# Kernel tuning notes

Hardware: AMD Instinct MI355X
Metric: run time of the kernel (lower is better)

The kernel has to match this reference:

```python
"""Hybrid conditioned decoder trunk: 4 layers, each with a parallel-head-group token mixer
(windowed stick-breaking attention | multi-scale causal pooling | chunked causal spatial-gating MLP)
followed by a dense SwiGLU FFN. Both sub-layers are adaLN-modulated by a per-sequence
conditioning vector c.

Inputs:  x (BATCH, SEQ, D_MODEL) float32, c (BATCH, D_MODEL) float32, stacked per-layer params.
Output:  (BATCH, SEQ, D_MODEL) float32.
"""
import jax, jax.numpy as jnp
from jax import lax
import numpy as np

D_MODEL = 1024
BATCH = 8
SEQ = 8192
DEPTH = 4

HEAD_DIM = 64
SB_WIDTH = D_MODEL // 2
SB_HEADS = SB_WIDTH // HEAD_DIM
Q_BLOCK = 128
SB_WINDOW = 512
KV_SPAN = SB_WINDOW + Q_BLOCK
POOL_WIDTH = D_MODEL // 4
POOL_WINDOWS = (2, 4, 8, 16)
POOL_GROUPS = len(POOL_WINDOWS)
POOL_GROUP_DIM = POOL_WIDTH // POOL_GROUPS
SG_WIDTH = D_MODEL // 4
SG_HEADS = 4
SG_HEAD_DIM = SG_WIDTH // SG_HEADS
CHUNK = 128
MIX_WIDTH = SB_WIDTH + POOL_WIDTH + SG_WIDTH
IN_WIDTH = 3 * SB_WIDTH + POOL_WIDTH + 2 * SG_WIDTH
SPLITS = tuple(int(i) for i in np.cumsum([SB_WIDTH, SB_WIDTH, SB_WIDTH, POOL_WIDTH, SG_WIDTH]))
D_FF = -(-8 * D_MODEL // (3 * 256)) * 256
N_MOD = 6
EPS = 1e-6


def rmsnorm(x, g):
    xf = x.astype(jnp.float32)
    y = xf * lax.rsqrt(jnp.mean(xf * xf, axis=-1, keepdims=True) + EPS)
    return (y * g.astype(jnp.float32)).astype(x.dtype)


def layernorm(x, g):
    xf = x.astype(jnp.float32)
    mu = jnp.mean(xf, axis=-1, keepdims=True)
    var = jnp.mean(jnp.square(xf - mu), axis=-1, keepdims=True)
    return ((xf - mu) * lax.rsqrt(var + EPS) * g.astype(jnp.float32)).astype(x.dtype)


def stick_breaking_attention(q, k, v):
    b, s, h, d = q.shape
    nb = s // Q_BLOCK
    qb = q.reshape(b, nb, Q_BLOCK, h, d).transpose(1, 0, 2, 3, 4)
    pad = ((0, 0), (SB_WINDOW, 0), (0, 0), (0, 0))
    kp = jnp.pad(k.astype(jnp.float32), pad)
    vp = jnp.pad(v.astype(jnp.float32), pad)
    scale = d ** -0.5

    def one_block(args):
        q_blk, i = args
        start = i * Q_BLOCK
        k_blk = lax.dynamic_slice_in_dim(kp, start, KV_SPAN, axis=1)
        v_blk = lax.dynamic_slice_in_dim(vp, start, KV_SPAN, axis=1)
        q_pos = i * Q_BLOCK + jnp.arange(Q_BLOCK)
        key_pos = i * Q_BLOCK - SB_WINDOW + jnp.arange(KV_SPAN)
        valid = ((key_pos[None, :] < q_pos[:, None])
                 & (key_pos[None, :] >= q_pos[:, None] - SB_WINDOW)
                 & (key_pos[None, :] >= 0))
        z = jnp.einsum('bqhd,bkhd->bhqk', q_blk.astype(jnp.float32), k_blk) * scale
        log_rest = jnp.where(valid, jax.nn.log_sigmoid(-z), 0.0)
        later = lax.cumsum(log_rest, axis=3, reverse=True) - log_rest
        w = jnp.where(valid, jnp.exp(log_rest + z + later), 0.0)
        return jnp.einsum('bhqk,bkhd->bqhd', w, v_blk)

    out = lax.map(one_block, (qb, jnp.arange(nb)))
    return out.transpose(1, 0, 2, 3, 4).reshape(b, s, h * d).astype(q.dtype)


def multiscale_pool(p, w_pool, pool_scale):
    b, s, _ = p.shape
    pg = p.astype(jnp.float32).reshape(b, s, POOL_GROUPS, POOL_GROUP_DIM)
    maxw = max(POOL_WINDOWS)
    csp = jnp.pad(jnp.cumsum(pg, axis=1), ((0, 0), (maxw, 0), (0, 0), (0, 0)))
    pos = jnp.arange(s)
    outs = []
    for g, w in enumerate(POOL_WINDOWS):
        window_sum = csp[:, maxw:, g] - csp[:, maxw - w:maxw - w + s, g]
        count = jnp.minimum(pos + 1, w).astype(jnp.float32)[None, :, None]
        outs.append(window_sum / count - pg[:, :, g])
    pooled = jnp.stack(outs, axis=2)
    mixed = jnp.einsum('bsgc,gce->bsge', pooled, w_pool.astype(jnp.float32))
    return (mixed.reshape(b, s, POOL_WIDTH) * pool_scale).astype(p.dtype)


def chunked_spatial_gating(u, vg, sg_norm, w_s, b_s):
    b, s, _ = u.shape
    n = s // CHUNK
    u = jax.nn.gelu(u)
    vn = layernorm(jax.nn.gelu(vg), sg_norm)
    vh = vn.reshape(b, n, CHUNK, SG_HEADS, SG_HEAD_DIM)
    causal = jnp.tril(jnp.ones((CHUNK, CHUNK), dtype=bool))
    ws = jnp.where(causal[None], w_s, 0.0)
    mixed = jnp.einsum('hts,bnshd->bnthd', ws, vh) + b_s.T[None, None, :, :, None]
    return u * mixed.reshape(b, s, SG_WIDTH)


def setup_inputs(seed: int = 0) -> dict:
    key = jax.random.key(seed)
    ks = jax.random.split(key, 20)
    f32 = jnp.float32
    nrm = lambda k, shape, s: jax.random.normal(k, shape, f32) * s
    return {
        'x': nrm(ks[0], (BATCH, SEQ, D_MODEL), 1.0),
        'c': nrm(ks[1], (BATCH, D_MODEL), 1.0),
        'w_ada': nrm(ks[2], (DEPTH, D_MODEL, N_MOD * D_MODEL), 0.5 * D_MODEL ** -0.5),
        'b_ada': nrm(ks[3], (DEPTH, N_MOD * D_MODEL), 0.02),
        'norm_mix_in': 1.0 + nrm(ks[4], (DEPTH, D_MODEL), 0.02),
        'w_in': nrm(ks[5], (DEPTH, D_MODEL, IN_WIDTH), D_MODEL ** -0.5),
        'w_pool': nrm(ks[6], (DEPTH, POOL_GROUPS, POOL_GROUP_DIM, POOL_GROUP_DIM), POOL_GROUP_DIM ** -0.5),
        'pool_scale': 1.0 + nrm(ks[7], (DEPTH, POOL_WIDTH), 0.1),
        'sg_norm': 1.0 + nrm(ks[8], (DEPTH, SG_WIDTH), 0.02),
        'w_s': nrm(ks[9], (DEPTH, SG_HEADS, CHUNK, CHUNK), CHUNK ** -0.5),
        'b_s': 1.0 + nrm(ks[10], (DEPTH, SG_HEADS, CHUNK), 0.02),
        'mix_norm': 1.0 + nrm(ks[11], (DEPTH, MIX_WIDTH), 0.02),
        'w_out': nrm(ks[12], (DEPTH, MIX_WIDTH, D_MODEL), MIX_WIDTH ** -0.5),
        'norm_ffn_in': 1.0 + nrm(ks[13], (DEPTH, D_MODEL), 0.02),
        'w_gate_up': nrm(ks[14], (DEPTH, D_MODEL, 2 * D_FF), D_MODEL ** -0.5),
        'w_down': nrm(ks[15], (DEPTH, D_FF, D_MODEL), D_FF ** -0.5),
        'final_norm': 1.0 + nrm(ks[16], (D_MODEL,), 0.02),
    }


def reference(x, c, w_ada, b_ada, norm_mix_in, w_in, w_pool, pool_scale, sg_norm, w_s, b_s,
              mix_norm, w_out, norm_ffn_in, w_gate_up, w_down, final_norm):
    b, s, _ = x.shape
    c_act = jax.nn.silu(c)
    for l in range(DEPTH):
        mod = (c_act @ w_ada[l] + b_ada[l])[:, None, :]
        sh1, sc1, g1, sh2, sc2, g2 = jnp.split(mod, N_MOD, axis=-1)

        h = rmsnorm(x, norm_mix_in[l]) * (1.0 + sc1) + sh1
        proj = h @ w_in[l]
        q, k, v, p, u, vg = jnp.split(proj, SPLITS, axis=-1)
        a_out = stick_breaking_attention(q.reshape(b, s, SB_HEADS, HEAD_DIM),
                                         k.reshape(b, s, SB_HEADS, HEAD_DIM),
                                         v.reshape(b, s, SB_HEADS, HEAD_DIM))
        p_out = multiscale_pool(p, w_pool[l], pool_scale[l])
        g_out = chunked_spatial_gating(u, vg, sg_norm[l], w_s[l], b_s[l])
        mn = mix_norm[l]
        merged = jnp.concatenate([
            rmsnorm(a_out, mn[:SB_WIDTH]),
            rmsnorm(p_out, mn[SB_WIDTH:SB_WIDTH + POOL_WIDTH]),
            rmsnorm(g_out, mn[SB_WIDTH + POOL_WIDTH:]),
        ], axis=-1)
        x = x + g1 * (merged @ w_out[l])

        h2 = rmsnorm(x, norm_ffn_in[l]) * (1.0 + sc2) + sh2
        gate, up = jnp.split(h2 @ w_gate_up[l], 2, axis=-1)
        x = x + g2 * ((jax.nn.silu(gate) * up) @ w_down[l])
    return rmsnorm(x, final_norm)
```

## Files before the change

kernel.hip:

```cpp
#include <hip/hip_runtime.h>
#include <hip/hip_cooperative_groups.h>
#include <cstdio>
#include <cstdint>
namespace cg = cooperative_groups;
#ifndef MK_MAX_STEP
#define MK_MAX_STEP 100
#define MK_PRO_MASK 7
#endif
#ifndef MK_ONE_LAUNCH
#define MK_ONE_LAUNCH 1
#endif
__device__ __forceinline__ int opaque_tid() { int t = threadIdx.x; asm volatile("" : "+v"(t)); return t; }
__device__ __forceinline__ int opaque_bid() { int b = blockIdx.x; asm volatile("" : "+s"(b)); return b; }
namespace pg8 {
#define PG8_LAS __attribute__((address_space(3)))
typedef unsigned short bf16_t;
typedef short bf16x8 __attribute__((ext_vector_type(8)));
typedef float f32x4 __attribute__((ext_vector_type(4)));
typedef unsigned u32x4 __attribute__((ext_vector_type(4)));
constexpr int BM = 256, BK = 64, HALF = 128, HTB = HALF * BK * 2  , STAGE_BYTES = 8 * HTB, NXCD = 8, WGM = 8;

__host__ __device__ __forceinline__ int lds_byte(int r, int c) { const int st = (r >> 4) * 2 + (c >> 5), rr = r & 15, cc = c & 31, ob = rr * 64 + cc * 2; return st * 1024 + (ob ^ (((ob >> 9) & 1) << 5)); }
__host__ __device__ __forceinline__ void stage_rc(int b, int& R, int& C) { const int st = b / 1024, sb = b % 1024, swz = sb ^ (((sb >> 9) & 1) << 5); R = (st >> 1) * 16 + swz / 64; C = (st & 1) * 32 + (swz % 64) / 2; }
__host__ __device__ __forceinline__ int perm32(int rho) { const int n = rho >> 4, i = rho & 15; return 8 * (i >> 2) + 4 * n + (i & 3); }
// ... 16 lines not shown

typedef unsigned u32x2 __attribute__((ext_vector_type(2)));
typedef float f32x2 __attribute__((ext_vector_type(2)));
typedef __bf16 bf16x2_t __attribute__((ext_vector_type(2)));
__device__ __forceinline__ unsigned cvt_pk_bf16(float lo, float hi) { f32x2 v = {lo, hi}; bf16x2_t b = __builtin_convertvector(v, bf16x2_t); return __builtin_bit_cast(unsigned, b); }
__device__ __forceinline__ float fast_sigmoid(float x) { return __builtin_amdgcn_rcpf(1.0f + __builtin_amdgcn_exp2f(-1.4426950408889634f * x)); }
__device__ __forceinline__ float gelu_tanh(float x) { const float u = 0.7978845608028654f * (x + 0.044715f * x * x * x); return x * fast_sigmoid(2.0f * u); }
__device__ __forceinline__ float silu_f(float x) { return x * fast_sigmoid(x); }

struct EpiProj {
    static constexpr bool PERM = true, AFTER_DRAIN = false;
    bf16_t* O; const float* rowsq; const float* shw;
    __device__ __forceinline__ void operator()(const f32x4 (&acc)[2][2][4][2], const Unit& u, int wr, int wc, int fr, int fq) const {
        const int row0 = u.pm * BM + wr * 64 + fr, col0 = u.pn * BM + wc * 32 + 8 * fq; const bool act = u.pn >= 7;
        f32x4 bv[2][2];
#pragma unroll
        for (int bj = 0; bj < 2; ++bj)
#pragma unroll
            for (int n = 0; n < 2; ++n) bv[bj][n] = rowsq ? *(const f32x4*)(shw + (size_t)(u.pm >> 5) * 2304 + col0 + bj * HALF + 4 * n) : (f32x4){0.f, 0.f, 0.f, 0.f};
        float rsv[2][4];
#pragma unroll
        for (int ai = 0; ai < 2; ++ai)
#pragma unroll
            for (int m = 0; m < 4; ++m) rsv[ai][m] = rowsq ? rowsq[row0 + ai * HALF + m * 16] : 0.f;
#pragma unroll
        for (int ai = 0; ai < 2; ++ai)
#pragma unroll
            for (int m = 0; m < 4; ++m) { bf16_t* rowp = O + (size_t)(row0 + ai * HALF + m * 16) * 2304 + col0;
                const float rs = rowsq ? __builtin_amdgcn_rsqf(rsv[ai][m] * (1.0f / 1024.0f) + 1e-6f) : 1.0f;
#pragma unroll
                for (int bj = 0; bj < 2; ++bj) { f32x4 v0 = acc[ai][bj][m][0] * rs + bv[bj][0], v1 = acc[ai][bj][m][1] * rs + bv[bj][1];
                    if (act) { v0 = (f32x4){gelu_tanh(v0[0]), gelu_tanh(v0[1]), gelu_tanh(v0[2]), gelu_tanh(v0[3])}; v1 = (f32x4){gelu_tanh(v1[0]), gelu_tanh(v1[1]), gelu_tanh(v1[2]), gelu_tanh(v1[3])}; }
                    u32x4 w; w.x = cvt_pk_bf16(v0[0], v0[1]); w.y = cvt_pk_bf16(v0[2], v0[3]); w.z = cvt_pk_bf16(v1[0], v1[1]); w.w = cvt_pk_bf16(v1[2], v1[3]);
                    *(u32x4*)(rowp + bj * HALF) = w; } }
    }
};
struct EpiSwiglu {
    static constexpr bool PERM = true, AFTER_DRAIN = false;
    bf16_t* O; const float* rowsq; const float* shw;
    __device__ __forceinline__ void operator()(const f32x4 (&acc)[2][2][4][2], const Unit& u, int wr, int wc, int fr, int fq) const {
        const int row0 = u.pm * BM + wr * 64 + fr, col0 = u.pn * HALF + wc * 32 + 8 * fq;
        const float* sp = shw + (size_t)(u.pm >> 5) * 5632 + u.pn * BM + wc * 32 + 8 * fq;
        const f32x4 bg0 = *(const f32x4*)(sp), bg1 = *(const f32x4*)(sp + 4), bu0 = *(const f32x4*)(sp + HALF), bu1 = *(const f32x4*)(sp + HALF + 4);
        float rsv[2][4];
#pragma unroll
        for (int ai = 0; ai < 2; ++ai)
#pragma unroll
            for (int m = 0; m < 4; ++m) rsv[ai][m] = rowsq[row0 + ai * HALF + m * 16];
#pragma unroll
        for (int ai = 0; ai < 2; ++ai)
#pragma unroll
            for (int m = 0; m < 4; ++m) { bf16_t* rowp = O + (size_t)(row0 + ai * HALF + m * 16) * 2816 + col0;
                const float rs = __builtin_amdgcn_rsqf(rsv[ai][m] * (1.0f / 1024.0f) + 1e-6f);
                const f32x4 g0 = acc[ai][0][m][0] * rs + bg0, g1 = acc[ai][0][m][1] * rs + bg1, u0 = acc[ai][1][m][0] * rs + bu0, u1 = acc[ai][1][m][1] * rs + bu1;
                u32x4 w; w.x = cvt_pk_bf16(silu_f(g0[0]) * u0[0], silu_f(g0[1]) * u0[1]); w.y = cvt_pk_bf16(silu_f(g0[2]) * u0[2], silu_f(g0[3]) * u0[3]);
                w.z = cvt_pk_bf16(silu_f(g1[0]) * u1[0], silu_f(g1[1]) * u1[1]); w.w = cvt_pk_bf16(silu_f(g1[2]) * u1[2], silu_f(g1[3]) * u1[3]);
                *(u32x4*)rowp = w; }
    }
};
struct EpiRes {
    static constexpr bool PERM = false, AFTER_DRAIN = false;
    const float* xin; float* xout; const float* gate;
    bf16_t* xs; float* rowsq; const float* gst;
    __device__ __forceinline__ void operator()(f32x4 (&acc)[2][2][4][2], const Unit& u, int wr, int wc, int fr, int fq) const {
        const int col0 = u.pn * BM + wc * 32 + 4 * fq; const float* gp = gate + (size_t)(u.pm >> 5) * 6144 + col0;
        const size_t base = (size_t)(u.pm * BM + wr * 64 + fr) * 1024 + col0;
        f32x4 xb[3][4];
#define EPIRES_LOAD(G) do { _Pragma("unroll") for (int bj_ = 0; bj_ < 2; ++bj_) _Pragma("unroll") for (int n_ = 0; n_ < 2; ++n_) \
            xb[(G) % 3][bj_ * 2 + n_] = *(const f32x4*)(xin + base + (size_t)(((G) >> 2) * HALF + ((G) & 3) * 16) * 1024 + bj_ * HALF + n_ * 16); } while (0)
        EPIRES_LOAD(0); EPIRES_LOAD(1);
        f32x4 gs[2][2];
        { f32x4 gv[2][2];
#pragma unroll
          for (int bj = 0; bj < 2; ++bj)
#pragma unroll
              for (int n = 0; n < 2; ++n) { gv[bj][n] = *(const f32x4*)(gp + bj * HALF + n * 16);
                  gs[bj][n] = xs ? *(const f32x4*)(gst + (size_t)(u.pm >> 5) * 1024 + col0 + bj * HALF + n * 16) : (f32x4){0.f, 0.f, 0.f, 0.f}; }
#pragma unroll
          for (int ai = 0; ai < 2; ++ai)
#pragma unroll
              for (int bj = 0; bj < 2; ++bj)
#pragma unroll
                  for (int m = 0; m < 4; ++m)
#pragma unroll
                      for (int n = 0; n < 2; ++n) acc[ai][bj][m][n] *= gv[bj][n]; }
#pragma unroll
        for (int g = 0; g < 8; ++g) { const int ai = g >> 2, m = g & 3;
            if (g + 2 < 8) EPIRES_LOAD(g + 2);
            { const int row = u.pm * BM + ai * HALF + wr * 64 + m * 16 + fr; const size_t off = (size_t)row * 1024 + col0; float ssq = 0.f;
#pragma unroll
                for (int bj = 0; bj < 2; ++bj)
#pragma unroll
                    for (int n = 0; n < 2; ++n) { const f32x4 xv = xb[g % 3][bj * 2 + n];
                        const f32x4 o = xv + acc[ai][bj][m][n];
                        *(f32x4*)(xout + off + bj * HALF + n * 16) = o;
                        if (xs) { ssq += (o[0] * o[0] + o[1] * o[1]) + (o[2] * o[2] + o[3] * o[3]); const f32x4 y = o * gs[bj][n];
                            u32x2 w; w.x = cvt_pk_bf16(y[0], y[1]); w.y = cvt_pk_bf16(y[2], y[3]); *(u32x2*)(xs + off + bj * HALF + n * 16) = w; } }
                if (xs) { ssq += __shfl_xor(ssq, 16); ssq += __shfl_xor(ssq, 32);
                    if (fq == 0) __hip_atomic_fetch_add(rowsq + row, ssq, __ATOMIC_RELAXED, __HIP_MEMORY_SCOPE_AGENT); } } }
#undef EPIRES_LOAD
    }
};
template <class Epi, class Sched, bool ALIGN_EPI = false, bool SP2 = false>
__device__ __forceinline__ void gemm_phase(PG8_LAS unsigned char* lds, const Gemm g, const Sched& S, const Epi& E) {
    const int tid = opaque_tid(), wid = __builtin_amdgcn_readfirstlane(tid >> 6), lane = tid & 63, wr = wid >> 2, wc = wid & 3, fr = lane & 15, fq = lane >> 4;
    const int K = g.K, nt = K / BK;
    unsigned voffA[2], voffB[2];
#pragma unroll
    for (int i = 0; i < 2; ++i) { int R, C; stage_rc(tid * 16 + i * 8192, R, C); const int Rb = Epi::PERM ? ((R & ~31) + perm32(R & 31)) : R;
        voffA[i] = (unsigned)(R * K + C) * 2u; voffB[i] = (unsigned)(Rb * K + C) * 2u; }
    const size_t kstep = (size_t)(BK * 2);
    const size_t hstep = (size_t)HALF * K * 2;
    const size_t tstep = 2 * hstep;
    const unsigned ldsw = (unsigned)wid * 1024u;
    const int aoff = lds_byte(wr * 64 + fr, fq * 8), boff = lds_byte(wc * 32 + fr, fq * 8);
#define PG8_SA(b, h) (((b) * 2 + (h)) * HTB)
#define PG8_SB(b, h) ((4 + (b) * 2 + (h)) * HTB)
#define PG8_STAGE(bufoff, gbase, voff) do { _Pragma("unroll") for (int _i = 0; _i < 2; ++_i) \
        __builtin_amdgcn_global_load_lds((const unsigned*)((const char*)(gbase) + (voff)[_i]), (PG8_LAS unsigned*)(lds + (bufoff) + ldsw + _i * 8192), 16, 0, 0); } while (0)
#define PG8_LDA(dst, b, h) do { _Pragma("unroll") for (int m = 0; m < 4; ++m) _Pragma("unroll") for (int k = 0; k < 2; ++k) dst[m][k] = *(const PG8_LAS bf16x8*)(lds + PG8_SA(b, h) + aoff + m * 2048 + k * 1024); } while (0)
#define PG8_LDB(dst, b, h) do { _Pragma("unroll") for (int n = 0; n < 2; ++n) _Pragma("unroll") for (int k = 0; k < 2; ++k) dst[n][k] = *(const PG8_LAS bf16x8*)(lds + PG8_SB(b, h) + boff + n * 2048 + k * 1024); } while (0)
#define PG8_MMA(ai, bj, At, Bt) do { __builtin_amdgcn_s_setprio(1); _Pragma("unroll") for (int m = 0; m < 4; ++m) _Pragma("unroll") for (int n = 0; n < 2; ++n) _Pragma("unroll") for (int k = 0; k < 2; ++k) \
        acc[ai][bj][m][n] = __builtin_amdgcn_mfma_f32_16x16x32_bf16(Bt[n][k], At[m][k], acc[ai][bj][m][n], 0, 0, 0); __builtin_amdgcn_s_setprio(0); } while (0)
// ... 97 lines not shown
}
#define LAS __attribute__((address_space(3)))
typedef unsigned short bf16_t;
typedef short bf16x8 __attribute__((ext_vector_type(8)));
typedef short s16x4 __attribute__((ext_vector_type(4)));
typedef float f32x4 __attribute__((ext_vector_type(4)));
typedef float f32x16 __attribute__((ext_vector_type(16)));
typedef unsigned u32x4 __attribute__((ext_vector_type(4)));
typedef unsigned u32x2 __attribute__((ext_vector_type(2)));
using pg8::cvt_pk_bf16;
constexpr int NB = 8, SEQ = 8192, D = 1024, M = NB * SEQ, INW = 2304, FF = 2816, GU = 2 * FF, DEPTH = 4, NMOD = 6144;
constexpr float EPS = 1e-6f;
constexpr size_t MiB = 1u << 20;
constexpr size_t WS_MOD = 0;
constexpr size_t WS_WSB = 1 * MiB;
constexpr size_t WS_WPB = WS_WSB + 512 * 1024;
constexpr size_t WS_W = 2 * MiB;
constexpr size_t W_IN_OFF = 0, W_OUT_OFF = 5 * MiB, W_GU_OFF = 7 * MiB, W_DN_OFF = 18 * MiB, W_LAYER = 23 * MiB + 512 * 1024;
constexpr size_t WS_H = 96 * MiB;
constexpr size_t WS_P = 224 * MiB;
constexpr size_t WS_END = 576 * MiB;
constexpr size_t WS_SHW1 = 577 * MiB;
constexpr size_t WS_SHW2 = 578 * MiB;
constexpr size_t WS_RSQA = 579 * MiB, WS_RSQB = 579 * MiB + 512 * 1024;
constexpr size_t WS_XS2 = 580 * MiB;
constexpr size_t WS_END2 = 708 * MiB;
constexpr size_t WS_GST = 576 * MiB + 512 * 1024;
constexpr size_t WS_BAR = WS_END;
static_assert(WS_W + 4 * W_LAYER <= WS_H && WS_H + (size_t)M * D * 2 <= WS_P && WS_P + (size_t)M * FF * 2 <= WS_END, "ws map");
constexpr int LDS_BYTES = 147456;
constexpr int NTHREADS = 512;

__device__ __forceinline__ void grid_bar(unsigned* ctr, unsigned& target) {
    target += gridDim.x;
    asm volatile("s_waitcnt vmcnt(0)" ::: "memory");
    __syncthreads();
    if (threadIdx.x == 0) {
        __builtin_amdgcn_fence(__ATOMIC_RELEASE, "agent");
        asm volatile("s_waitcnt vmcnt(0)" ::: "memory");
        __hip_atomic_fetch_add(ctr, 1u, __ATOMIC_RELAXED, __HIP_MEMORY_SCOPE_AGENT);
        while (__hip_atomic_load(ctr, __ATOMIC_RELAXED, __HIP_MEMORY_SCOPE_AGENT) < target) __builtin_amdgcn_s_sleep(1);
        __builtin_amdgcn_fence(__ATOMIC_ACQUIRE, "agent");
        asm volatile("s_waitcnt vmcnt(0)" ::: "memory");
    }
    __syncthreads();
}
struct Args { const float* in[17]; float* out; unsigned char* ws; int ph_lo, ph_hi; };

__device__ __forceinline__ float wave_sum(float v) {
// ... 85 lines not shown
        for (int j = 0; j < 4; ++j) sv[b][j] = *(const f32x4*)(sh + (size_t)b * NMOD + 16 * lane + 4 * j);
    for (int n = gw >> 3; n < N; n += NGW >> 3) {
        const u32x4 w0 = *(const u32x4*)(WT + (size_t)n * D + 16 * lane), w1 = *(const u32x4*)(WT + (size_t)n * D + 16 * lane + 8);
        const f32x4 f0 = {bflo(w0.x), bfhi(w0.x), bflo(w0.y), bfhi(w0.y)}, f1 = {bflo(w0.z), bfhi(w0.z), bflo(w0.w), bfhi(w0.w)};
        const f32x4 f2 = {bflo(w1.x), bfhi(w1.x), bflo(w1.y), bfhi(w1.y)}, f3 = {bflo(w1.z), bfhi(w1.z), bflo(w1.w), bfhi(w1.w)};
        float r[8];
#pragma unroll
        for (int b = 0; b < 8; ++b) { const f32x4 p = sv[b][0] * f0 + sv[b][1] * f1 + sv[b][2] * f2 + sv[b][3] * f3; r[b] = wave_sum((p[0] + p[1]) + (p[2] + p[3])); }
        if (lane == 0) {
#pragma unroll
            for (int b = 0; b < 8; ++b) out[(size_t)b * N + n] = r[b]; }
    }
}
__device__ __forceinline__ void phase_gst(const Args& a) {
    const float* mod = (const float*)(a.ws + WS_MOD); float* gst = (float*)(a.ws + WS_GST);
    for (int i = opaque_bid() * NTHREADS + opaque_tid(); i < DEPTH * 2 * 8 * D; i += gridDim.x * NTHREADS) {
        const int k = i & 1023, b = (i >> 10) & 7, which = (i >> 13) & 1, l = i >> 14;
        gst[i] = a.in[which ? 13 : 4][l * D + k] * (1.0f + mod[(size_t)(l * 8 + b) * NMOD + (which ? 4096 : 1024) + k]); }
}
__device__ __forceinline__ void zero_rows(float* p) {
    for (int i = opaque_bid() * NTHREADS + opaque_tid(); i < M; i += gridDim.x * NTHREADS) p[i] = 0.f;
}

__device__ __forceinline__ void phase_norm(const float* xin, const float* g, const float* sh, const float* sc, bf16_t* hout) {
    const int tid = opaque_tid(), lane = tid & 63, wave = tid >> 6, gw = opaque_bid() * 8 + wave, NGW = gridDim.x * 8;
    const int b = gw & 7, r0 = gw >> 3, rstep = NGW >> 3;
    f32x4 gs[4], sv[4];
#pragma unroll
    for (int j = 0; j < 4; ++j) { const int col = 4 * lane + 256 * j; const f32x4 gg = *(const f32x4*)(g + col), ss = *(const f32x4*)(sc + (size_t)b * NMOD + col);
        gs[j] = gg * (ss + 1.0f); sv[j] = *(const f32x4*)(sh + (size_t)b * NMOD + col); }
    for (int r = r0; r < SEQ; r += rstep) {
        const size_t row = (size_t)b * SEQ + r; const f32x4* xr = (const f32x4*)(xin + row * D) + lane;
        f32x4 v[4]; float s = 0.f;
#pragma unroll
        for (int j = 0; j < 4; ++j) { v[j] = xr[64 * j]; s += (v[j][0] * v[j][0] + v[j][1] * v[j][1]) + (v[j][2] * v[j][2] + v[j][3] * v[j][3]); }
        const float rstd = __builtin_amdgcn_rsqf(wave_sum(s) * (1.0f / D) + EPS);
        u32x2* o = (u32x2*)(hout + row * D) + lane;
#pragma unroll
        for (int j = 0; j < 4; ++j) { const f32x4 y = v[j] * rstd * gs[j] + sv[j]; u32x2 w; w.x = cvt_pk_bf16(y[0], y[1]); w.y = cvt_pk_bf16(y[2], y[3]); o[64 * j] = w; }
    }
}
__device__ __forceinline__ void phase_final(const float* xin, const float* g, float* out) {
    const int tid = opaque_tid(), lane = tid & 63, wave = tid >> 6, gw = opaque_bid() * 8 + wave, NGW = gridDim.x * 8;
    f32x4 gs[4];
#pragma unroll
    for (int j = 0; j < 4; ++j) gs[j] = *(const f32x4*)(g + 4 * lane + 256 * j);
    for (int row = gw; row < M; row += NGW) {
        const f32x4* xr = (const f32x4*)(xin + (size_t)row * D) + lane; f32x4 v[4]; float s = 0.f;
#pragma unroll
        for (int j = 0; j < 4; ++j) { v[j] = xr[64 * j]; s += (v[j][0] * v[j][0] + v[j][1] * v[j][1]) + (v[j][2] * v[j][2] + v[j][3] * v[j][3]); }
        const float rstd = __builtin_amdgcn_rsqf(wave_sum(s) * (1.0f / D) + EPS);
        f32x4* o = (f32x4*)(out + (size_t)row * D) + lane;
#pragma unroll
        for (int j = 0; j < 4; ++j) o[64 * j] = v[j] * rstd * gs[j];
    }
}
__device__ __forceinline__ void attn_unit(int unit, const bf16_t* proj, bf16_t* merged, const float* mn, LAS unsigned char* lds, int wave, int lane) {
    const int b = unit >> 8, q0 = (unit & 255) * 32, n = lane & 31, h = lane >> 5, hd = wave;
    const size_t rowbase = (size_t)b * SEQ;
    constexpr float C1 = 0.125f * 1.4426950408889634f;
    bf16x8 bq[4];
    { const bf16_t* qp = proj + (rowbase + q0 + n) * INW + hd * 64 + 8 * h;
#pragma unroll
      for (int s = 0; s < 4; ++s) bq[s] = *(const bf16x8*)(qp + 16 * s); }
    f32x16 o0, o1;
#pragma unroll
    for (int i = 0; i < 16; ++i) { o0[i] = 0.f; o1[i] = 0.f; }
    float carry = 1.f;
    LAS unsigned char* kl = lds + wave * 9216; LAS unsigned char* vl = kl + 4608;
    const int nkt = min(17, (q0 >> 5) + 1);
    const int q4 = (lane & 15) >> 2, p4 = lane & 3, blk = (lane >> 4) & 1;
    u32x4 kv[4], vv[4];
    const bf16_t* kp = proj + (rowbase + q0) * INW + 512 + hd * 64 + (size_t)(lane >> 3) * INW + (lane & 7) * 8;
// ... 31 lines not shown
            float later = carry * T[g];
#pragma unroll
            for (int j = 3; j >= 0; --j) { const int i = 4 * g + j; w[i] = be[i] * later; later *= om[i]; }
        }
        carry *= tot;
        const bool done = __builtin_amdgcn_ballot_w64(carry >= 1e-20f) == 0ull;
        bf16x8 wf[2];
#pragma unroll
        for (int s = 0; s < 2; ++s) { u32x4 p; p.x = cvt_pk_bf16(w[8 * s], w[8 * s + 1]); p.y = cvt_pk_bf16(w[8 * s + 2], w[8 * s + 3]); p.z = cvt_pk_bf16(w[8 * s + 4], w[8 * s + 5]); p.w = cvt_pk_bf16(w[8 * s + 6], w[8 * s + 7]); wf[s] = __builtin_bit_cast(bf16x8, p); }
#pragma unroll
        for (int s = 0; s < 2; ++s) {
            LAS const unsigned char* vb = vl + (16 * s + 4 * h + q4) * 144 + 32 * blk + 8 * p4;
            const s16x4 lo0 = vtr(vb), hi0 = vtr(vb + 8 * 144), lo1 = vtr(vb + 64), hi1 = vtr(vb + 8 * 144 + 64);
            o0 = MFMA32(cat8(lo0, hi0), wf[s], o0);
            o1 = MFMA32(cat8(lo1, hi1), wf[s], o1);
        }
        asm volatile("" ::: "memory");
        if (done) break;
    }
    float ss = 0.f;
#pragma unroll
    for (int i = 0; i < 16; ++i) ss += o0[i] * o0[i] + o1[i] * o1[i];
    ss += __shfl_xor(ss, 32);
    LAS float* ex = (LAS float*)(lds + 73728);
    if (h == 0) ex[wave * 32 + n] = ss;
    __syncthreads();
    float tot = 0.f;
#pragma unroll
    for (int w8 = 0; w8 < 8; ++w8) tot += ex[w8 * 32 + n];
    const float rstd = __builtin_amdgcn_rsqf(tot * (1.0f / 512.0f) + EPS);
    bf16_t* op = merged + (rowbase + q0 + n) * D + hd * 64 + 4 * h;
    const float* mp = mn + hd * 64 + 4 * h;
#pragma unroll
    for (int g = 0; g < 4; ++g) {
        const f32x4 m0 = *(const f32x4*)(mp + 8 * g), m1 = *(const f32x4*)(mp + 32 + 8 * g);
        u32x2 a0, a1;
        a0.x = cvt_pk_bf16(o0[4 * g] * rstd * m0[0], o0[4 * g + 1] * rstd * m0[1]); a0.y = cvt_pk_bf16(o0[4 * g + 2] * rstd * m0[2], o0[4 * g + 3] * rstd * m0[3]);
        a1.x = cvt_pk_bf16(o1[4 * g] * rstd * m1[0], o1[4 * g + 1] * rstd * m1[1]); a1.y = cvt_pk_bf16(o1[4 * g + 2] * rstd * m1[2], o1[4 * g + 3] * rstd * m1[3]);
        *(u32x2*)(op + 8 * g) = a0; *(u32x2*)(op + 32 + 8 * g) = a1;
    }
    __syncthreads();
}

__device__ __forceinline__ void sg_unit(int unit, const bf16_t* proj, bf16_t* merged, const float* mn, const float* sgn, const bf16_t* wsb, const float* bs, LAS unsigned char* lds, int tid, int wave, int lane) {
    const size_t R0 = (size_t)unit * 128;
    constexpr int RS = 528;
    { const int t = tid >> 2, part = tid & 3;
      const bf16_t* vp = proj + (R0 + t) * INW + 2048 + 64 * part;
      u32x4 raw[8];
#pragma unroll
      for (int i = 0; i < 8; ++i) raw[i] = *(const u32x4*)(vp + 8 * i);
      float s = 0.f;
#pragma unroll
      for (int i = 0; i < 8; ++i) s += (bflo(raw[i].x) + bfhi(raw[i].x)) + (bflo(raw[i].y) + bfhi(raw[i].y)) + (bflo(raw[i].z) + bfhi(raw[i].z)) + (bflo(raw[i].w) + bfhi(raw[i].w));
      s += __shfl_xor(s, 1); s += __shfl_xor(s, 2);
      const float mean = s * (1.0f / 256.0f);
      float q = 0.f;
#pragma unroll
      for (int i = 0; i < 8; ++i) { float d;
          d = bflo(raw[i].x) - mean; q += d * d; d = bfhi(raw[i].x) - mean; q += d * d; d = bflo(raw[i].y) - mean; q += d * d; d = bfhi(raw[i].y) - mean; q += d * d;
          d = bflo(raw[i].z) - mean; q += d * d; d = bfhi(raw[i].z) - mean; q += d * d; d = bflo(raw[i].w) - mean; q += d * d; d = bfhi(raw[i].w) - mean; q += d * d; }
      q += __shfl_xor(q, 1); q += __shfl_xor(q, 2);
      const float rstd = __builtin_amdgcn_rsqf(q * (1.0f / 256.0f) + EPS);
      const float* gp = sgn + 64 * part;
// ... 94 lines not shown
        s += __shfl_xor(s, 32);
        if (h == 0) ex[g * 128 + 32 * (2 * ttp + a) + n] = s; }
    __syncthreads();
#pragma unroll
    for (int a = 0; a < 2; ++a) { const int t = 32 * (2 * ttp + a) + n;
        const float tot = (ex[t] + ex[128 + t]) + (ex[256 + t] + ex[384 + t]);
        const float rstd = __builtin_amdgcn_rsqf(tot * (1.0f / 256.0f) + EPS);
#pragma unroll
        for (int e2 = 0; e2 < 2; ++e2) { const int ebase = 64 * g + 32 * e2 + 4 * h;
            bf16_t* op = merged + (T0 + t) * D + 512 + ebase; const float* mp = mn + 512 + ebase;
#pragma unroll
            for (int gg = 0; gg < 4; ++gg) { const f32x4 m0 = *(const f32x4*)(mp + 8 * gg); u32x2 a0;
                a0.x = cvt_pk_bf16(acc[a][e2][4 * gg] * rstd * m0[0], acc[a][e2][4 * gg + 1] * rstd * m0[1]); a0.y = cvt_pk_bf16(acc[a][e2][4 * gg + 2] * rstd * m0[2], acc[a][e2][4 * gg + 3] * rstd * m0[3]);
                *(u32x2*)(op + 8 * gg) = a0; } } }
    __syncthreads();
}

__device__ __forceinline__ void phase_mix(const Args& a, int l, LAS unsigned char* lds) {
    const int tid = opaque_tid(), lane = tid & 63, wave = __builtin_amdgcn_readfirstlane(tid >> 6), G = gridDim.x, bid = opaque_bid();
    const bf16_t* proj = (const bf16_t*)(a.ws + WS_P); bf16_t* merged = (bf16_t*)(a.ws + WS_H);
    const float* mn = a.in[11] + (size_t)l * D;
    { const int per = (M / 32 + G - 1) / G;
      for (int u = bid * per; u < min(M / 32, (bid + 1) * per); ++u) attn_unit(u, proj, merged, mn, lds, wave, lane); }
    { const float* sgn = a.in[8] + l * 256; const bf16_t* wsb = (const bf16_t*)(a.ws + WS_WSB) + (size_t)l * 4 * 128 * 128; const float* bs = a.in[10] + l * 4 * 128;
      for (int u = bid; u < M / 128; u += G) sg_unit(u, proj, merged, mn, sgn, wsb, bs, lds, tid, wave, lane); }
    { const bf16_t* wpb = (const bf16_t*)(a.ws + WS_WPB) + (size_t)l * 4 * 64 * 64; const float* pscale = a.in[7] + l * 256;
      for (int u = bid; u < M / 128; u += G) pool_unit(u, proj, merged, mn, wpb, pscale, lds, tid, wave, lane); }
}
constexpr int N_STEPS = 3 + 5 * DEPTH;
__global__ void __launch_bounds__(NTHREADS, 2) fwd(Args args) {
    extern __shared__ __attribute__((aligned(16))) unsigned char lds_raw[];
    LAS unsigned char* lds = (LAS unsigned char*)lds_raw;
#if MK_ONE_LAUNCH
#define SEAM() grid_bar(bar_ctr, bar_target)
#define SEAM_CG() do { __syncthreads(); cg::this_grid().sync(); } while (0)
#else
#define SEAM() do { } while (0)
#define SEAM_CG() do { } while (0)
#endif
#define RUN(k) (args.ph_lo <= (k) && (k) < args.ph_hi && (k) < MK_MAX_STEP)
    unsigned char* ws = args.ws;
    const float* mod = (const float*)(ws + WS_MOD);
    bf16_t* hbuf = (bf16_t*)(ws + WS_H); bf16_t* pbuf = (bf16_t*)(ws + WS_P);
    unsigned* bar_ctr = (unsigned*)(ws + WS_BAR); unsigned bar_target = 0u; (void)bar_ctr; (void)bar_target;
    if (RUN(0)) phase_pro(args, lds);
    SEAM_CG();
    bf16_t* xs2 = (bf16_t*)(ws + WS_XS2); float* rsqA = (float*)(ws + WS_RSQA); float* rsqB = (float*)(ws + WS_RSQB);
    if (RUN(1)) { phase_pro2(args); phase_gst(args); phase_norm(args.in[0], args.in[4], mod, mod + 1024, hbuf); }
    SEAM();
#pragma nounroll
    for (int l = 0; l < DEPTH; ++l) {
        const int s0 = 2 + 5 * l;
        const float* xin = (l == 0) ? args.in[0] : args.out;
        const float* modl = mod + (size_t)l * 8 * NMOD;
        const unsigned char* wl = ws + WS_W + (size_t)l * W_LAYER;
        if (RUN(s0 + 0)) { zero_rows(rsqA);
            pg8::Gemm g{hbuf, (const bf16_t*)(wl + W_IN_OFF), M, INW, D}; pg8::StaticOrder S; S.init(M, INW, gridDim.x, opaque_bid());
            pg8::EpiProj E{pbuf, l == 0 ? nullptr : rsqB, (const float*)(ws + WS_SHW1) + (size_t)l * 8 * INW};
            pg8::gemm_phase<pg8::EpiProj, pg8::StaticOrder, true, true>(lds, g, S, E); }
        SEAM();
        if (RUN(s0 + 1)) phase_mix(args, l, lds);
        SEAM();
        if (RUN(s0 + 2)) { pg8::Gemm g{hbuf, (const bf16_t*)(wl + W_OUT_OFF), M, D, D}; pg8::StaticOrder S; S.init(M, D, gridDim.x, opaque_bid());
            pg8::EpiRes E{xin, args.out, modl + 2048, xs2, rsqA, (const float*)(ws + WS_GST) + (size_t)(l * 2 + 1) * 8 * D};
            pg8::gemm_phase<pg8::EpiRes, pg8::StaticOrder, true, true>(lds, g, S, E); }
        SEAM();
        if (RUN(s0 + 3)) { zero_rows(rsqB);
            pg8::Gemm g{xs2, (const bf16_t*)(wl + W_GU_OFF), M, GU, D}; pg8::StaticOrder S; S.init(M, GU, gridDim.x, opaque_bid());
            pg8::EpiSwiglu E{pbuf, rsqA, (const float*)(ws + WS_SHW2) + (size_t)l * 8 * GU};
            pg8::gemm_phase<pg8::EpiSwiglu, pg8::StaticOrder, true, true>(lds, g, S, E); }
        SEAM();
        if (RUN(s0 + 4)) { const bool last = (l == DEPTH - 1); const int ln = last ? l : l + 1;
            pg8::Gemm g{pbuf, (const bf16_t*)(wl + W_DN_OFF), M, D, FF}; pg8::StaticOrder S; S.init(M, D, gridDim.x, opaque_bid());
            pg8::EpiRes E{args.out, args.out, modl + 5120, last ? nullptr : hbuf, rsqB, (const float*)(ws + WS_GST) + (size_t)(ln * 2) * 8 * D};
            pg8::gemm_phase<pg8::EpiRes, pg8::StaticOrder, true, true>(lds, g, S, E); }
        SEAM();
    }
    if (RUN(N_STEPS - 1)) phase_final(args.out, args.in[16], args.out);
#undef RUN
#undef SEAM
#undef SEAM_CG
}

extern "C" void kernel_launch(void* const* d_in, const int* in_sizes, int n_in, void* d_out, int out_size, void* d_ws, size_t ws_size, hipStream_t stream) {
    static int grid = 0;
    if (grid == 0) {
        if (n_in != 17 || in_sizes[0] != M * D || out_size != M * D || ws_size < WS_END2) { fprintf(stderr, "kernel_launch: unexpected shapes (n_in %d in0 %d out %d ws %zu)\n", n_in, n_in > 0 ? in_sizes[0] : -1, out_size, ws_size); grid = -1; return; }
        int dev = 0, cus = 0, per_cu = 0;
        if (hipGetDevice(&dev) != hipSuccess || hipDeviceGetAttribute(&cus, hipDeviceAttributeMultiprocessorCount, dev) != hipSuccess) { grid = -1; return; }
        if (hipFuncSetAttribute((const void*)fwd, hipFuncAttributeMaxDynamicSharedMemorySize, LDS_BYTES) != hipSuccess) { fprintf(stderr, "kernel_launch: hipFuncSetAttribute failed\n"); grid = -1; return; }
        if (hipOccupancyMaxActiveBlocksPerMultiprocessor(&per_cu, (const void*)fwd, NTHREADS, LDS_BYTES) != hipSuccess || per_cu < 1) { fprintf(stderr, "kernel_launch: occupancy query gave %d\n", per_cu); per_cu = 1; }
        (void)hipGetLastError();
        grid = cus * per_cu;
    }
    if (grid < 0) return;
    Args a{};
    for (int i = 0; i < 17; ++i) a.in[i] = (const float*)d_in[i];
    a.out = (float*)d_out; a.ws = (unsigned char*)d_ws;
#if MK_ONE_LAUNCH
    if (hipMemsetAsync((char*)d_ws + WS_BAR, 0, 256, stream) != hipSuccess) { fprintf(stderr, "kernel_launch: memset failed\n"); return; }
    a.ph_lo = 0; a.ph_hi = N_STEPS;
// ... 8 lines not shown
```

Baseline: 8.063 ms.

## Keep residual stream in bf16 and replace row-sumsq atomics with per-tile partials

```diff
diff --git a/kernel.hip b/kernel.hip
--- a/kernel.hip
+++ b/kernel.hip
@@ -62,7 +62,7 @@
 #pragma unroll
         for (int ai = 0; ai < 2; ++ai)
 #pragma unroll
-            for (int m = 0; m < 4; ++m) rsv[ai][m] = rowsq ? rowsq[row0 + ai * HALF + m * 16] : 0.f;
+            for (int m = 0; m < 4; ++m) { const int r_ = row0 + ai * HALF + m * 16; rsv[ai][m] = rowsq ? (rowsq[r_] + rowsq[65536 + r_]) + (rowsq[131072 + r_] + rowsq[196608 + r_]) : 0.f; }
 #pragma unroll
         for (int ai = 0; ai < 2; ++ai)
 #pragma unroll
@@ -86,7 +86,7 @@
 #pragma unroll
         for (int ai = 0; ai < 2; ++ai)
 #pragma unroll
-            for (int m = 0; m < 4; ++m) rsv[ai][m] = rowsq[row0 + ai * HALF + m * 16];
+            for (int m = 0; m < 4; ++m) { const int r_ = row0 + ai * HALF + m * 16; rsv[ai][m] = (rowsq[r_] + rowsq[65536 + r_]) + (rowsq[131072 + r_] + rowsq[196608 + r_]); }
 #pragma unroll
         for (int ai = 0; ai < 2; ++ai)
 #pragma unroll
@@ -99,23 +99,22 @@
     }
 };
 struct EpiRes {
-    static constexpr bool PERM = false, AFTER_DRAIN = false;
-    const float* xin; float* xout; const float* gate;
-    bf16_t* xs; float* rowsq; const float* gst;
+    static constexpr bool PERM = true, AFTER_DRAIN = false;
+    bf16_t* x; const float* gate; bf16_t* xs; float* rowsq; const float* gst; PG8_LAS float* sl;
     __device__ __forceinline__ void operator()(f32x4 (&acc)[2][2][4][2], const Unit& u, int wr, int wc, int fr, int fq) const {
-        const int col0 = u.pn * BM + wc * 32 + 4 * fq; const float* gp = gate + (size_t)(u.pm >> 5) * 6144 + col0;
+        const int col0 = u.pn * BM + wc * 32 + 8 * fq; const float* gp = gate + (size_t)(u.pm >> 5) * 6144 + col0;
         const size_t base = (size_t)(u.pm * BM + wr * 64 + fr) * 1024 + col0;
-        f32x4 xb[3][4];
-#define EPIRES_LOAD(G) do { _Pragma("unroll") for (int bj_ = 0; bj_ < 2; ++bj_) _Pragma("unroll") for (int n_ = 0; n_ < 2; ++n_) \
-            xb[(G) % 3][bj_ * 2 + n_] = *(const f32x4*)(xin + base + (size_t)(((G) >> 2) * HALF + ((G) & 3) * 16) * 1024 + bj_ * HALF + n_ * 16); } while (0)
+        u32x4 xb[3][2];
+#define EPIRES_LOAD(G) do { _Pragma("unroll") for (int bj_ = 0; bj_ < 2; ++bj_) \
+            xb[(G) % 3][bj_] = *(const u32x4*)(x + base + (size_t)(((G) >> 2) * HALF + ((G) & 3) * 16) * 1024 + bj_ * HALF); } while (0)
         EPIRES_LOAD(0); EPIRES_LOAD(1);
         f32x4 gs[2][2];
         { f32x4 gv[2][2];
 #pragma unroll
           for (int bj = 0; bj < 2; ++bj)
 #pragma unroll
-              for (int n = 0; n < 2; ++n) { gv[bj][n] = *(const f32x4*)(gp + bj * HALF + n * 16);
-                  gs[bj][n] = xs ? *(const f32x4*)(gst + (size_t)(u.pm >> 5) * 1024 + col0 + bj * HALF + n * 16) : (f32x4){0.f, 0.f, 0.f, 0.f}; }
+              for (int n = 0; n < 2; ++n) { gv[bj][n] = *(const f32x4*)(gp + bj * HALF + 4 * n);
+                  gs[bj][n] = xs ? *(const f32x4*)(gst + (size_t)(u.pm >> 5) * 1024 + col0 + bj * HALF + 4 * n) : (f32x4){0.f, 0.f, 0.f, 0.f}; }
 #pragma unroll
           for (int ai = 0; ai < 2; ++ai)
 #pragma unroll
@@ -127,18 +126,25 @@
 #pragma unroll
         for (int g = 0; g < 8; ++g) { const int ai = g >> 2, m = g & 3;
             if (g + 2 < 8) EPIRES_LOAD(g + 2);
-            { const int row = u.pm * BM + ai * HALF + wr * 64 + m * 16 + fr; const size_t off = (size_t)row * 1024 + col0; float ssq = 0.f;
-#pragma unroll
-                for (int bj = 0; bj < 2; ++bj)
-#pragma unroll
-                    for (int n = 0; n < 2; ++n) { const f32x4 xv = xb[g % 3][bj * 2 + n];
-                        const f32x4 o = xv + acc[ai][bj][m][n];
-                        *(f32x4*)(xout + off + bj * HALF + n * 16) = o;
-                        if (xs) { ssq += (o[0] * o[0] + o[1] * o[1]) + (o[2] * o[2] + o[3] * o[3]); const f32x4 y = o * gs[bj][n];
-                            u32x2 w; w.x = cvt_pk_bf16(y[0], y[1]); w.y = cvt_pk_bf16(y[2], y[3]); *(u32x2*)(xs + off + bj * HALF + n * 16) = w; } }
-                if (xs) { ssq += __shfl_xor(ssq, 16); ssq += __shfl_xor(ssq, 32);
-                    if (fq == 0) __hip_atomic_fetch_add(rowsq + row, ssq, __ATOMIC_RELAXED, __HIP_MEMORY_SCOPE_AGENT); } } }
+            const int row = u.pm * BM + ai * HALF + wr * 64 + m * 16 + fr; const size_t off = (size_t)row * 1024 + col0; float ssq = 0.f;
+#pragma unroll
+            for (int bj = 0; bj < 2; ++bj) { const u32x4 xr = xb[g % 3][bj];
+                const f32x4 o0 = (f32x4){__uint_as_float(xr.x << 16), __uint_as_float(xr.x & 0xffff0000u), __uint_as_float(xr.y << 16), __uint_as_float(xr.y & 0xffff0000u)} + acc[ai][bj][m][0];
+                const f32x4 o1 = (f32x4){__uint_as_float(xr.z << 16), __uint_as_float(xr.z & 0xffff0000u), __uint_as_float(xr.w << 16), __uint_as_float(xr.w & 0xffff0000u)} + acc[ai][bj][m][1];
+                u32x4 w; w.x = cvt_pk_bf16(o0[0], o0[1]); w.y = cvt_pk_bf16(o0[2], o0[3]); w.z = cvt_pk_bf16(o1[0], o1[1]); w.w = cvt_pk_bf16(o1[2], o1[3]);
+                *(u32x4*)(x + off + bj * HALF) = w;
+                if (xs) { ssq += ((o0[0] * o0[0] + o0[1] * o0[1]) + (o0[2] * o0[2] + o0[3] * o0[3])) + ((o1[0] * o1[0] + o1[1] * o1[1]) + (o1[2] * o1[2] + o1[3] * o1[3]));
+                    const f32x4 y0 = o0 * gs[bj][0], y1 = o1 * gs[bj][1];
+                    u32x4 v; v.x = cvt_pk_bf16(y0[0], y0[1]); v.y = cvt_pk_bf16(y0[2], y0[3]); v.z = cvt_pk_bf16(y1[0], y1[1]); v.w = cvt_pk_bf16(y1[2], y1[3]);
+                    *(u32x4*)(xs + off + bj * HALF) = v; } }
+            if (xs) { ssq += __shfl_xor(ssq, 16); ssq += __shfl_xor(ssq, 32);
+                if (fq == 0) sl[wc * 256 + ai * HALF + wr * 64 + m * 16 + fr] = ssq; } }
 #undef EPIRES_LOAD
+        if (xs) {
+            asm volatile("s_waitcnt lgkmcnt(0)" ::: "memory"); __builtin_amdgcn_s_barrier(); asm volatile("" ::: "memory");
+            const int t = (wr * 4 + wc) * 64 + fq * 16 + fr;
+            if (t < 256) rowsq[(size_t)u.pn * 65536 + u.pm * BM + t] = (sl[t] + sl[256 + t]) + (sl[512 + t] + sl[768 + t]);
+        }
     }
 };
 template <class Epi, class Sched, bool ALIGN_EPI = false, bool SP2 = false>
@@ -282,9 +288,10 @@
 constexpr size_t WS_END = 576 * MiB;
 constexpr size_t WS_SHW1 = 577 * MiB;
 constexpr size_t WS_SHW2 = 578 * MiB;
-constexpr size_t WS_RSQA = 579 * MiB, WS_RSQB = 579 * MiB + 512 * 1024;
+constexpr size_t WS_RSQA = 836 * MiB, WS_RSQB = 837 * MiB;
 constexpr size_t WS_XS2 = 580 * MiB;
-constexpr size_t WS_END2 = 708 * MiB;
+constexpr size_t WS_XB = 708 * MiB;
+constexpr size_t WS_END2 = 838 * MiB;
 constexpr size_t WS_GST = 576 * MiB + 512 * 1024;
 constexpr size_t WS_BAR = WS_END;
 static_assert(WS_W + 4 * W_LAYER <= WS_H && WS_H + (size_t)M * D * 2 <= WS_P && WS_P + (size_t)M * FF * 2 <= WS_END, "ws map");
@@ -416,7 +423,7 @@
     for (int i = opaque_bid() * NTHREADS + opaque_tid(); i < M; i += gridDim.x * NTHREADS) p[i] = 0.f;
 }
 
-__device__ __forceinline__ void phase_norm(const float* xin, const float* g, const float* sh, const float* sc, bf16_t* hout) {
+__device__ __forceinline__ void phase_norm(const float* xin, const float* g, const float* sh, const float* sc, bf16_t* hout, bf16_t* xbout) {
     const int tid = opaque_tid(), lane = tid & 63, wave = tid >> 6, gw = opaque_bid() * 8 + wave, NGW = gridDim.x * 8;
     const int b = gw & 7, r0 = gw >> 3, rstep = NGW >> 3;
     f32x4 gs[4], sv[4];
@@ -429,20 +436,21 @@
 #pragma unroll
         for (int j = 0; j < 4; ++j) { v[j] = xr[64 * j]; s += (v[j][0] * v[j][0] + v[j][1] * v[j][1]) + (v[j][2] * v[j][2] + v[j][3] * v[j][3]); }
         const float rstd = __builtin_amdgcn_rsqf(wave_sum(s) * (1.0f / D) + EPS);
-        u32x2* o = (u32x2*)(hout + row * D) + lane;
-#pragma unroll
-        for (int j = 0; j < 4; ++j) { const f32x4 y = v[j] * rstd * gs[j] + sv[j]; u32x2 w; w.x = cvt_pk_bf16(y[0], y[1]); w.y = cvt_pk_bf16(y[2], y[3]); o[64 * j] = w; }
-    }
-}
-__device__ __forceinline__ void phase_final(const float* xin, const float* g, float* out) {
+        u32x2* o = (u32x2*)(hout + row * D) + lane; u32x2* ox = (u32x2*)(xbout + row * D) + lane;
+#pragma unroll
+        for (int j = 0; j < 4; ++j) { const f32x4 y = v[j] * rstd * gs[j] + sv[j]; u32x2 w; w.x = cvt_pk_bf16(y[0], y[1]); w.y = cvt_pk_bf16(y[2], y[3]); o[64 * j] = w;
+            u32x2 wx; wx.x = cvt_pk_bf16(v[j][0], v[j][1]); wx.y = cvt_pk_bf16(v[j][2], v[j][3]); ox[64 * j] = wx; }
+    }
+}
+__device__ __forceinline__ void phase_final(const bf16_t* xb, const float* g, float* out) {
     const int tid = opaque_tid(), lane = tid & 63, wave = tid >> 6, gw = opaque_bid() * 8 + wave, NGW = gridDim.x * 8;
     f32x4 gs[4];
 #pragma unroll
     for (int j = 0; j < 4; ++j) gs[j] = *(const f32x4*)(g + 4 * lane + 256 * j);
     for (int row = gw; row < M; row += NGW) {
-        const f32x4* xr = (const f32x4*)(xin + (size_t)row * D) + lane; f32x4 v[4]; float s = 0.f;
-#pragma unroll
-        for (int j = 0; j < 4; ++j) { v[j] = xr[64 * j]; s += (v[j][0] * v[j][0] + v[j][1] * v[j][1]) + (v[j][2] * v[j][2] + v[j][3] * v[j][3]); }
+        const u32x2* xr = (const u32x2*)(xb + (size_t)row * D) + lane; f32x4 v[4]; float s = 0.f;
+#pragma unroll
+        for (int j = 0; j < 4; ++j) { const u32x2 r = xr[64 * j]; v[j] = (f32x4){bflo(r.x), bfhi(r.x), bflo(r.y), bfhi(r.y)}; s += (v[j][0] * v[j][0] + v[j][1] * v[j][1]) + (v[j][2] * v[j][2] + v[j][3] * v[j][3]); }
         const float rstd = __builtin_amdgcn_rsqf(wave_sum(s) * (1.0f / D) + EPS);
         f32x4* o = (f32x4*)(out + (size_t)row * D) + lane;
 #pragma unroll
@@ -520,24 +528,26 @@
 #pragma unroll
     for (int i = 0; i < 16; ++i) ss += o0[i] * o0[i] + o1[i] * o1[i];
     ss += __shfl_xor(ss, 32);
-    LAS float* ex = (LAS float*)(lds + 73728);
+    LAS float* ex = (LAS float*)(lds + 73728 + (unit & 1) * 1024);
     if (h == 0) ex[wave * 32 + n] = ss;
+    const float* mp = mn + hd * 64 + 4 * h;
+    f32x4 mv0[4], mv1[4];
+#pragma unroll
+    for (int g = 0; g < 4; ++g) { mv0[g] = *(const f32x4*)(mp + 8 * g); mv1[g] = *(const f32x4*)(mp + 32 + 8 * g); }
     __syncthreads();
     float tot = 0.f;
 #pragma unroll
     for (int w8 = 0; w8 < 8; ++w8) tot += ex[w8 * 32 + n];
     const float rstd = __builtin_amdgcn_rsqf(tot * (1.0f / 512.0f) + EPS);
     bf16_t* op = merged + (rowbase + q0 + n) * D + hd * 64 + 4 * h;
-    const float* mp = mn + hd * 64 + 4 * h;
 #pragma unroll
     for (int g = 0; g < 4; ++g) {
-        const f32x4 m0 = *(const f32x4*)(mp + 8 * g), m1 = *(const f32x4*)(mp + 32 + 8 * g);
+        const f32x4 m0 = mv0[g], m1 = mv1[g];
         u32x2 a0, a1;
         a0.x = cvt_pk_bf16(o0[4 * g] * rstd * m0[0], o0[4 * g + 1] * rstd * m0[1]); a0.y = cvt_pk_bf16(o0[4 * g + 2] * rstd * m0[2], o0[4 * g + 3] * rstd * m0[3]);
         a1.x = cvt_pk_bf16(o1[4 * g] * rstd * m1[0], o1[4 * g + 1] * rstd * m1[1]); a1.y = cvt_pk_bf16(o1[4 * g + 2] * rstd * m1[2], o1[4 * g + 3] * rstd * m1[3]);
         *(u32x2*)(op + 8 * g) = a0; *(u32x2*)(op + 32 + 8 * g) = a1;
     }
-    __syncthreads();
 }
 
 __device__ __forceinline__ void sg_unit(int unit, const bf16_t* proj, bf16_t* merged, const float* mn, const float* sgn, const bf16_t* wsb, const float* bs, LAS unsigned char* lds, int tid, int wave, int lane) {
@@ -678,6 +688,7 @@
     const float* mn = a.in[11] + (size_t)l * D;
     { const int per = (M / 32 + G - 1) / G;
       for (int u = bid * per; u < min(M / 32, (bid + 1) * per); ++u) attn_unit(u, proj, merged, mn, lds, wave, lane); }
+    __syncthreads();
     { const float* sgn = a.in[8] + l * 256; const bf16_t* wsb = (const bf16_t*)(a.ws + WS_WSB) + (size_t)l * 4 * 128 * 128; const float* bs = a.in[10] + l * 4 * 128;
       for (int u = bid; u < M / 128; u += G) sg_unit(u, proj, merged, mn, sgn, wsb, bs, lds, tid, wave, lane); }
     { const bf16_t* wpb = (const bf16_t*)(a.ws + WS_WPB) + (size_t)l * 4 * 64 * 64; const float* pscale = a.in[7] + l * 256;
@@ -701,16 +712,15 @@
     unsigned* bar_ctr = (unsigned*)(ws + WS_BAR); unsigned bar_target = 0u; (void)bar_ctr; (void)bar_target;
     if (RUN(0)) phase_pro(args, lds);
     SEAM_CG();
-    bf16_t* xs2 = (bf16_t*)(ws + WS_XS2); float* rsqA = (float*)(ws + WS_RSQA); float* rsqB = (float*)(ws + WS_RSQB);
-    if (RUN(1)) { phase_pro2(args); phase_gst(args); phase_norm(args.in[0], args.in[4], mod, mod + 1024, hbuf); }
+    bf16_t* xbres = (bf16_t*)(ws + WS_XB); bf16_t* xs2 = (bf16_t*)(ws + WS_XS2); float* rsqA = (float*)(ws + WS_RSQA); float* rsqB = (float*)(ws + WS_RSQB);
+    if (RUN(1)) { phase_pro2(args); phase_gst(args); phase_norm(args.in[0], args.in[4], mod, mod + 1024, hbuf, xbres); }
     SEAM();
 #pragma nounroll
     for (int l = 0; l < DEPTH; ++l) {
         const int s0 = 2 + 5 * l;
-        const float* xin = (l == 0) ? args.in[0] : args.out;
         const float* modl = mod + (size_t)l * 8 * NMOD;
         const unsigned char* wl = ws + WS_W + (size_t)l * W_LAYER;
-        if (RUN(s0 + 0)) { zero_rows(rsqA);
+        if (RUN(s0 + 0)) {
             pg8::Gemm g{hbuf, (const bf16_t*)(wl + W_IN_OFF), M, INW, D}; pg8::StaticOrder S; S.init(M, INW, gridDim.x, opaque_bid());
             pg8::EpiProj E{pbuf, l == 0 ? nullptr : rsqB, (const float*)(ws + WS_SHW1) + (size_t)l * 8 * INW};
             pg8::gemm_phase<pg8::EpiProj, pg8::StaticOrder, true, true>(lds, g, S, E); }
@@ -718,21 +728,21 @@
         if (RUN(s0 + 1)) phase_mix(args, l, lds);
         SEAM();
         if (RUN(s0 + 2)) { pg8::Gemm g{hbuf, (const bf16_t*)(wl + W_OUT_OFF), M, D, D}; pg8::StaticOrder S; S.init(M, D, gridDim.x, opaque_bid());
-            pg8::EpiRes E{xin, args.out, modl + 2048, xs2, rsqA, (const float*)(ws + WS_GST) + (size_t)(l * 2 + 1) * 8 * D};
+            pg8::EpiRes E{xbres, modl + 2048, xs2, rsqA, (const float*)(ws + WS_GST) + (size_t)(l * 2 + 1) * 8 * D, (LAS float*)(lds + 131072)};
             pg8::gemm_phase<pg8::EpiRes, pg8::StaticOrder, true, true>(lds, g, S, E); }
         SEAM();
-        if (RUN(s0 + 3)) { zero_rows(rsqB);
+        if (RUN(s0 + 3)) {
             pg8::Gemm g{xs2, (const bf16_t*)(wl + W_GU_OFF), M, GU, D}; pg8::StaticOrder S; S.init(M, GU, gridDim.x, opaque_bid());
             pg8::EpiSwiglu E{pbuf, rsqA, (const float*)(ws + WS_SHW2) + (size_t)l * 8 * GU};
             pg8::gemm_phase<pg8::EpiSwiglu, pg8::StaticOrder, true, true>(lds, g, S, E); }
         SEAM();
         if (RUN(s0 + 4)) { const bool last = (l == DEPTH - 1); const int ln = last ? l : l + 1;
             pg8::Gemm g{pbuf, (const bf16_t*)(wl + W_DN_OFF), M, D, FF}; pg8::StaticOrder S; S.init(M, D, gridDim.x, opaque_bid());
-            pg8::EpiRes E{args.out, args.out, modl + 5120, last ? nullptr : hbuf, rsqB, (const float*)(ws + WS_GST) + (size_t)(ln * 2) * 8 * D};
+            pg8::EpiRes E{xbres, modl + 5120, last ? nullptr : hbuf, rsqB, (const float*)(ws + WS_GST) + (size_t)(ln * 2) * 8 * D, (LAS float*)(lds + 131072)};
             pg8::gemm_phase<pg8::EpiRes, pg8::StaticOrder, true, true>(lds, g, S, E); }
         SEAM();
     }
-    if (RUN(N_STEPS - 1)) phase_final(args.out, args.in[16], args.out);
+    if (RUN(N_STEPS - 1)) phase_final(xbres, args.in[16], args.out);
 #undef RUN
 #undef SEAM
 #undef SEAM_CG
```

Measured after the change: 7.634 ms (median of 2 runs). 1.06x faster.
